# Optimization experiments

Hardware: AMD Instinct MI355X
Metric: run time of the kernel (lower is better)

## Reference

```python
"""Hybrid streaming encoder trunk: one inference step for two request groups sharing weights.

Each layer (DEPTH layers, identical structure, separate weights):
  adaLN(c) -> shift/scale/gate for two sub-layers
  mixing sub-layer: RMSNorm, modulate, ONE combined input projection D_MODEL -> D_IN whose columns are
    partitioned into  [pool channels (512) | sgu u (512) | sgu v (512)],
    mixer A: multi-scale causal average pooling (4 channel groups, trailing windows 2/4/8/16,
             cumulative-sum form) minus the token, per-group linear map, per-channel scale
    mixer B: gMLP spatial gating unit on 128-position chunks, 4 head groups, each with its own
             lower-triangular (diagonal included) 128x128 position-mixing matrix and bias
    outputs concatenated [A | B] -> ONE output projection -> gated residual add
  channel sub-layer: RMSNorm, modulate, squared-ReLU MLP (4*D_MODEL) -> gated residual add
Final RMSNorm.

Inputs:
  x_prompt   (BATCH, SEQ, D_MODEL)          first frames of new streams, positions 0..SEQ-1
  x_sample   (DEC_BATCH, DEC_SEQ, D_MODEL)  next frames, positions PAST_LEN..PAST_LEN+DEC_SEQ-1
  state_pool (DEPTH, DEC_BATCH, POOL_KEEP, POOL_WIDTH)  last 15 pooling-input rows per layer
  c_prompt   (BATCH, D_MODEL), c_sample (DEC_BATCH, D_MODEL)  conditioning vectors
  weights (leading DEPTH axis where per layer)
Output tuple:
  y_prompt             (BATCH, SEQ, D_MODEL)
  y_sample             (DEC_BATCH, DEC_SEQ, D_MODEL)
  state_pool_prompt    (DEPTH, BATCH, POOL_KEEP, POOL_WIDTH)      pooling rows left by the prompt
  state_pool_sample    (DEPTH, DEC_BATCH, POOL_KEEP, POOL_WIDTH)  updated pooling rows of the sample group
  state_sgu_v_sample   (DEPTH, DEC_BATCH, DEC_SEQ, SGU_WIDTH)     normalised v rows of the open 128-chunk
"""
import jax, jax.numpy as jnp
from jax import lax

D_MODEL = 1024
BATCH = 16
SEQ = 4096
DEPTH = 2
DEC_BATCH = 8
DEC_SEQ = 64
PAST_LEN = 4096

D_MIX = D_MODEL
POOL_WIDTH = D_MIX // 2
POOL_GROUPS = 4
POOL_GROUP_DIM = POOL_WIDTH // POOL_GROUPS
POOL_WINDOWS = (2, 4, 8, 16)
POOL_KEEP = max(POOL_WINDOWS) - 1
SGU_WIDTH = D_MIX - POOL_WIDTH
SGU_HEADS = 4
SGU_HEAD_DIM = SGU_WIDTH // SGU_HEADS
SGU_CHUNK = 128
D_IN = POOL_WIDTH + 2 * SGU_WIDTH
D_FF = 4 * D_MODEL
N_MOD = 6
EPS = 1e-6


def rms_norm(x, g):
    xf = x.astype(jnp.float32)
    y = xf * lax.rsqrt(jnp.mean(xf * xf, axis=-1, keepdims=True) + EPS)
    return (y * g.astype(jnp.float32)).astype(x.dtype)


def layer_norm(x, g, b):
    xf = x.astype(jnp.float32)
    mu = jnp.mean(xf, axis=-1, keepdims=True)
    var = jnp.mean(jnp.square(xf - mu), axis=-1, keepdims=True)
    y = (xf - mu) * lax.rsqrt(var + EPS)
    return (y * g.astype(jnp.float32) + b.astype(jnp.float32)).astype(x.dtype)


def pool_mixer(a, prev, pos0, w_pool, scale):
    """a: (B, L, POOL_WIDTH), prev: (B, POOL_KEEP, POOL_WIDTH) earlier pooling-input rows.
    Trailing mean over window w (count = frames available) minus the token, per-group linear, scale."""
    B, L, _ = a.shape
    xp = jnp.concatenate([prev.astype(a.dtype), a], axis=1)
    xf = xp.astype(jnp.float32)
    csum = jnp.concatenate([jnp.zeros((B, 1, POOL_WIDTH), jnp.float32),
                            jnp.cumsum(xf, axis=1)], axis=1)
    pos = pos0 + jnp.arange(L, dtype=jnp.int32)
    means = []
    for g, w in enumerate(POOL_WINDOWS):
        sl = slice(g * POOL_GROUP_DIM, (g + 1) * POOL_GROUP_DIM)
        hi = csum[:, POOL_KEEP + 1:, sl]
        lo = csum[:, POOL_KEEP + 1 - w:POOL_KEEP + 1 - w + L, sl]
        cnt = jnp.minimum(pos + 1, w).astype(jnp.float32)
        means.append((hi - lo) / cnt[None, :, None])
    pooled = jnp.concatenate(means, axis=-1)
    d = (pooled - a.astype(jnp.float32)).astype(a.dtype)
    d = d.reshape(B, L, POOL_GROUPS, POOL_GROUP_DIM)
    out = jnp.einsum('blgc,gcd->blgd', d, w_pool).reshape(B, L, POOL_WIDTH) * scale
    new_prev = xp[:, -POOL_KEEP:]
    return out, new_prev


def spatial_gating(u, v, w_s, b_s):
    """u, v: (B, L, SGU_WIDTH); chunks of SGU_CHUNK positions (or one open chunk of L < SGU_CHUNK).
    out = u * (tril(W_s) v + b) per head group."""
    B, L, _ = v.shape
    T = min(L, SGU_CHUNK)
    n = L // T
    mask = jnp.tril(jnp.ones((T, T), dtype=bool))
    w = jnp.where(mask[None], w_s[:, :T, :T], jnp.zeros((), w_s.dtype))
    vh = v.reshape(B, n, T, SGU_HEADS, SGU_HEAD_DIM)
    mixed = jnp.einsum('hts,bnshc->bnthc', w, vh) + b_s[:, :T].T[None, None, :, :, None]
    return u * mixed.reshape(B, L, SGU_WIDTH)


def trunk_layer(x, c, prev_pool, pos0, w_ada, b_ada, norm_mix_g, w_in, w_pool, pool_scale,
                v_norm_g, v_norm_b, w_spatial, b_spatial, w_out, norm_ffn_g, w_ff1, w_ff2):
    mod = jax.nn.silu(c) @ w_ada + b_ada
    sh1, sc1, g1, sh2, sc2, g2 = jnp.split(mod, N_MOD, axis=-1)
    h = rms_norm(x, norm_mix_g) * (1.0 + sc1[:, None]) + sh1[:, None]
    z = h @ w_in
    a = z[..., :POOL_WIDTH]
    u = jax.nn.gelu(z[..., POOL_WIDTH:POOL_WIDTH + SGU_WIDTH], approximate=False)
    v = layer_norm(jax.nn.gelu(z[..., POOL_WIDTH + SGU_WIDTH:], approximate=False), v_norm_g, v_norm_b)
    ya, new_prev = pool_mixer(a, prev_pool, pos0, w_pool, pool_scale)
    yb = spatial_gating(u, v, w_spatial, b_spatial)
    x = x + g1[:, None] * (jnp.concatenate([ya, yb], axis=-1) @ w_out)
    h2 = rms_norm(x, norm_ffn_g) * (1.0 + sc2[:, None]) + sh2[:, None]
    f = jnp.square(jax.nn.relu(h2 @ w_ff1)) @ w_ff2
    x = x + g2[:, None] * f
    return x, new_prev, v


def setup_inputs(seed: int = 0) -> dict:
    key = jax.random.key(seed)
    ks = jax.random.split(key, 20)
    f32 = jnp.float32
    nrm = lambda k, shape: jax.random.normal(k, shape, f32)
    return {
        "x_prompt": nrm(ks[0], (BATCH, SEQ, D_MODEL)),
        "x_sample": nrm(ks[1], (DEC_BATCH, DEC_SEQ, D_MODEL)),
        "state_pool": nrm(ks[2], (DEPTH, DEC_BATCH, POOL_KEEP, POOL_WIDTH)),
        "c_prompt": nrm(ks[3], (BATCH, D_MODEL)),
        "c_sample": nrm(ks[4], (DEC_BATCH, D_MODEL)),
        "w_ada": nrm(ks[5], (DEPTH, D_MODEL, N_MOD * D_MODEL)) * (0.5 * D_MODEL ** -0.5),
        "b_ada": nrm(ks[6], (DEPTH, N_MOD * D_MODEL)) * 0.02,
        "norm_mix_g": 1.0 + 0.05 * nrm(ks[7], (DEPTH, D_MODEL)),
        "w_in": nrm(ks[8], (DEPTH, D_MODEL, D_IN)) * D_MODEL ** -0.5,
        "w_pool": nrm(ks[9], (DEPTH, POOL_GROUPS, POOL_GROUP_DIM, POOL_GROUP_DIM)) * POOL_GROUP_DIM ** -0.5,
        "pool_scale": 1.0 + 0.1 * nrm(ks[10], (DEPTH, POOL_WIDTH)),
        "v_norm_g": 1.0 + 0.05 * nrm(ks[11], (DEPTH, SGU_WIDTH)),
        "v_norm_b": 0.02 * nrm(ks[12], (DEPTH, SGU_WIDTH)),
        "w_spatial": nrm(ks[13], (DEPTH, SGU_HEADS, SGU_CHUNK, SGU_CHUNK)) * SGU_CHUNK ** -0.5,
        "b_spatial": 1.0 + 0.1 * nrm(ks[14], (DEPTH, SGU_HEADS, SGU_CHUNK)),
        "w_out": nrm(ks[15], (DEPTH, D_MIX, D_MODEL)) * D_MIX ** -0.5,
        "norm_ffn_g": 1.0 + 0.05 * nrm(ks[16], (DEPTH, D_MODEL)),
        "w_ff1": nrm(ks[17], (DEPTH, D_MODEL, D_FF)) * D_MODEL ** -0.5,
        "w_ff2": nrm(ks[18], (DEPTH, D_FF, D_MODEL)) * D_FF ** -0.5,
        "final_norm_g": 1.0 + 0.05 * nrm(ks[19], (D_MODEL,)),
    }


def reference(x_prompt, x_sample, state_pool, c_prompt, c_sample, w_ada, b_ada, norm_mix_g, w_in,
              w_pool, pool_scale, v_norm_g, v_norm_b, w_spatial, b_spatial, w_out, norm_ffn_g,
              w_ff1, w_ff2, final_norm_g):
    xp, xs = x_prompt, x_sample
    pool_p, pool_s, v_s = [], [], []
    for l in range(DEPTH):
        lw = (w_ada[l], b_ada[l], norm_mix_g[l], w_in[l], w_pool[l], pool_scale[l], v_norm_g[l],
              v_norm_b[l], w_spatial[l], b_spatial[l], w_out[l], norm_ffn_g[l], w_ff1[l], w_ff2[l])
        prev0 = jnp.zeros((xp.shape[0], POOL_KEEP, POOL_WIDTH), xp.dtype)
        xp, np_p, _ = trunk_layer(xp, c_prompt, prev0, 0, *lw)
        xs, np_s, vs = trunk_layer(xs, c_sample, state_pool[l], PAST_LEN, *lw)
        pool_p.append(np_p)
        pool_s.append(np_s)
        v_s.append(vs)
    y_prompt = rms_norm(xp, final_norm_g)
    y_sample = rms_norm(xs, final_norm_g)
    state_pool_prompt = jnp.stack(pool_p, axis=0)
    state_pool_sample = jnp.stack(pool_s, axis=0)
    state_sgu_v_sample = jnp.stack(v_s, axis=0)
    return (y_prompt, y_sample, state_pool_prompt, state_pool_sample, state_sgu_v_sample)
```

## Files before the change

### kernel.hip

```cpp
#include <hip/hip_runtime.h>
#include <hip/hip_cooperative_groups.h>
#include <cstdio>
namespace cg = cooperative_groups;

#ifndef MK_SINGLE
#define MK_SINGLE 1
#endif

#define LAS __attribute__((address_space(3)))
typedef unsigned short bf16_t;
typedef short bf16x8 __attribute__((ext_vector_type(8)));
typedef short s16x4 __attribute__((ext_vector_type(4)));
typedef float f32x4 __attribute__((ext_vector_type(4)));
typedef float f32x2 __attribute__((ext_vector_type(2)));
typedef unsigned u32x4 __attribute__((ext_vector_type(4)));
typedef unsigned u32x2 __attribute__((ext_vector_type(2)));

constexpr int D = 1024, NBP = 16, SEQ = 4096, MP = NBP * SEQ, NBS = 8, DSEQ = 64, MS = NBS * DSEQ, MT = MP + MS;
constexpr int DIN = 1536, DFF = 4096, DEPTH = 2, NBT = NBP + NBS, PW = 512, SW = 512, NMOD = 6 * D;
constexpr float EPS = 1e-6f;
constexpr int NTHREADS = 512;

constexpr size_t WS_WIN_T = 0;
constexpr size_t WS_WOUT_T = WS_WIN_T + (size_t)DEPTH * DIN * D * 2;
constexpr size_t WS_W1_T = WS_WOUT_T + (size_t)DEPTH * D * D * 2;
constexpr size_t WS_W2_T = WS_W1_T + (size_t)DEPTH * DFF * D * 2;
constexpr size_t WS_WP_T = WS_W2_T + (size_t)DEPTH * DFF * D * 2;
constexpr size_t WS_WSP = WS_WP_T + (size_t)DEPTH * 4 * 128 * 128 * 2;
constexpr size_t WS_MOD = WS_WSP + (size_t)DEPTH * 4 * 128 * 128 * 2;
constexpr size_t WS_SHWIN = WS_MOD + (size_t)DEPTH * NBT * NMOD * 4;
constexpr size_t WS_SHW1 = WS_SHWIN + (size_t)DEPTH * NBT * DIN * 4;
constexpr size_t WS_SSQ1 = WS_SHW1 + (size_t)DEPTH * NBT * DFF * 4;
constexpr size_t WS_SSQ2 = WS_SSQ1 + (size_t)MT * 16 * 4;
constexpr size_t WS_STV = WS_SSQ2 + (size_t)MT * 16 * 4;
constexpr size_t WS_XG = WS_STV + (size_t)MT * 16 * 4;
constexpr size_t WS_F1 = WS_XG + (size_t)MT * D * 2;
constexpr size_t WS_A = WS_F1;
constexpr size_t WS_U = WS_A + (size_t)MT * PW * 2;
constexpr size_t WS_GV = WS_U + (size_t)MT * SW * 2;
constexpr size_t WS_CAT = WS_GV + (size_t)MT * SW * 2;
constexpr size_t WS_END = WS_F1 + (size_t)MT * DFF * 2;

constexpr size_t OUT_Y = 0;
constexpr size_t OUT_SPP = (size_t)MT * D;
constexpr size_t OUT_SPS = OUT_SPP + (size_t)DEPTH * NBP * 15 * PW;
constexpr size_t OUT_SV = OUT_SPS + (size_t)DEPTH * NBS * 15 * PW;

struct Params {
    const float* in[20];
    float* out;
    unsigned char* ws;
    int ph_lo, ph_hi;
};
enum { I_XP = 0, I_XS, I_SPOOL, I_CP, I_CS, I_WADA, I_BADA, I_GMIX, I_WIN, I_WPOOL, I_PSCALE, I_VG, I_VB, I_WSP, I_BSP, I_WOUT, I_GFFN, I_W1, I_W2, I_GFIN };

__device__ __forceinline__ unsigned cvt_pk_bf16(float lo, float hi) { unsigned r; asm volatile("v_cvt_pk_bf16_f32 %0, %1, %2" : "=v"(r) : "v"(lo), "v"(hi)); return r; }
__device__ __forceinline__ float bflo(unsigned w) { return __uint_as_float(w << 16); }
__device__ __forceinline__ float bfhi(unsigned w) { return __uint_as_float(w & 0xffff0000u); }
__device__ __forceinline__ int batch_of(int row) { return row < MP ? (row >> 12) : NBP + ((row - MP) >> 6); }
__device__ __forceinline__ f32x2 gelu_pk(f32x2 v) {
    const f32x2 av = __builtin_elementwise_abs(v), d = av * 0.2316418882f + 1.0f;
    f32x2 t; t.x = __builtin_amdgcn_rcpf(d.x); t.y = __builtin_amdgcn_rcpf(d.y);
    f32x2 q = t * 0.5307027145f + (-0.7265760135f); q = q * t + 0.7107068705f; q = q * t + (-0.142248368f); q = q * t + 0.127414796f; q = q * t;
    const f32x2 s = (v * v) * (-0.72134752044f);
    f32x2 e; e.x = __builtin_amdgcn_exp2f(s.x); e.y = __builtin_amdgcn_exp2f(s.y);
    const f32x2 m = v * (q * e), r = v - m;
    f32x2 o; o.x = v.x < 0.f ? m.x : r.x; o.y = v.y < 0.f ? m.y : r.y; return o;
}
__device__ __forceinline__ f32x4 gelu4(f32x4 v) { f32x2 a = gelu_pk((f32x2){v[0], v[1]}), b = gelu_pk((f32x2){v[2], v[3]}); return (f32x4){a.x, a.y, b.x, b.y}; }
__device__ __forceinline__ float wave_sum(float v) {
#pragma unroll
    for (int o = 32; o >= 1; o >>= 1) v += __shfl_xor(v, o);
    return v;
}
__device__ __forceinline__ float quad_row_sum(float v) { v += __shfl_xor(v, 16); v += __shfl_xor(v, 32); return v; }

namespace pg8 {
constexpr int BM = 256, BK = 64, HALF = 128, HTB = HALF * BK * 2, STAGE_BYTES = 8 * HTB, NXCD = 8, WGM = 8;
__device__ __forceinline__ int lds_byte(int r, int c) { const int st = (r >> 4) * 2 + (c >> 5), rr = r & 15, cc = c & 31, ob = rr * 64 + cc * 2; return st * 1024 + (ob ^ (((ob >> 9) & 1) << 5)); }
__device__ __forceinline__ void stage_rc(int b, int& R, int& C) { const int st = b / 1024, sb = b % 1024, swz = sb ^ (((sb >> 9) & 1) << 5); R = (st >> 1) * 16 + swz / 64; C = (st & 1) * 32 + (swz % 64) / 2; }
struct Unit { int pm, pn; };
struct Gemm { const bf16_t* A; const bf16_t* Bt; int M, N, K; };
struct StaticOrder {
    int nM, nN, nwg, G, c;
    __device__ void init(int M, int N, int G_, int c_) { nM = M / BM; nN = N / BM; nwg = nM * nN; G = G_; c = c_; }
    __device__ bool next(int i, Unit& u) const {
        const long L = (long)i * G + c; if (L >= nwg) return false;
        int wgid = (int)L; { const int q = nwg / NXCD, r = nwg % NXCD, xcd = wgid % NXCD, off = wgid / NXCD; wgid = (xcd < r ? xcd * (q + 1) : r * (q + 1) + (xcd - r) * q) + off; }
        const int nig = WGM * nN, gid = wgid / nig, fm = gid * WGM, gsz = (nM - fm) < WGM ? (nM - fm) : WGM;
        u.pm = fm + ((wgid % nig) % gsz); u.pn = (wgid % nig) / gsz; return true;
    }
};

template <class Epi>
__device__ __forceinline__ void gemm_phase(LAS unsigned char* lds, const Gemm g, const StaticOrder& S, const Epi& E) {
    int tid_ = threadIdx.x; asm volatile("" : "+v"(tid_));
    const int tid = tid_, wid = __builtin_amdgcn_readfirstlane(tid >> 6), lane = tid & 63, wr = wid >> 2, wc = wid & 3, fr = lane & 15, fq = lane >> 4;
    const int K = g.K, nt = K / BK;
    unsigned voffA[2], voffB[2];
#pragma unroll
    for (int i = 0; i < 2; ++i) { int R, C; stage_rc(tid * 16 + i * 8192, R, C); voffA[i] = (unsigned)(R * K + C) * 2u; voffB[i] = (unsigned)(R * K + C) * 2u; }
    const size_t kstep = (size_t)(BK * 2);
    const size_t hstep = (size_t)HALF * K * 2;
    const size_t tstep = 2 * hstep;
    const unsigned ldsw = (unsigned)wid * 1024u;
    const int aoff = lds_byte(wr * 64 + fr, fq * 8), boff = lds_byte(wc * 32 + fr, fq * 8);
#define PG8_SA(b, h) (((b) * 2 + (h)) * HTB)
#define PG8_SB(b, h) ((4 + (b) * 2 + (h)) * HTB)
#define PG8_STAGE(bufoff, gbase, voff) do { _Pragma("unroll") for (int _i = 0; _i < 2; ++_i) \
        __builtin_amdgcn_global_load_lds((const unsigned*)((const char*)(gbase) + (voff)[_i]), (LAS unsigned*)(lds + (bufoff) + ldsw + _i * 8192), 16, 0, 0); } while (0)
#define PG8_LDA(dst, b, h) do { _Pragma("unroll") for (int m = 0; m < 4; ++m) _Pragma("unroll") for (int k = 0; k < 2; ++k) dst[m][k] = *(const LAS bf16x8*)(lds + PG8_SA(b, h) + aoff + m * 2048 + k * 1024); } while (0)
#define PG8_LDB(dst, b, h) do { _Pragma("unroll") for (int n = 0; n < 2; ++n) _Pragma("unroll") for (int k = 0; k < 2; ++k) dst[n][k] = *(const LAS bf16x8*)(lds + PG8_SB(b, h) + boff + n * 2048 + k * 1024); } while (0)
#define PG8_MMA(ai, bj, At, Bt) do { __builtin_amdgcn_s_setprio(1); _Pragma("unroll") for (int m = 0; m < 4; ++m) _Pragma("unroll") for (int n = 0; n < 2; ++n) _Pragma("unroll") for (int k = 0; k < 2; ++k) \
        acc[ai][bj][m][n] = __builtin_amdgcn_mfma_f32_16x16x32_bf16(Bt[n][k], At[m][k], acc[ai][bj][m][n], 0, 0, 0); __builtin_amdgcn_s_setprio(0); } while (0)
#define PG8_WAIT_V(n) asm volatile("s_waitcnt vmcnt(" #n ")" ::: "memory")
#define PG8_WAIT_L(n) asm volatile("s_waitcnt lgkmcnt(" #n ")" ::: "memory")
#define PG8_BAR __builtin_amdgcn_s_barrier()
#define PG8_SCHED __builtin_amdgcn_sched_barrier(0)
    Unit cur, nxt; int ui = 0;
    if (!S.next(0, cur)) return;
    f32x4 acc[2][2][4][2];
#pragma unroll
    for (int a = 0; a < 2; ++a)
#pragma unroll
// ... 145 lines not shown
                            const unsigned co = (colb + CO[bj][n]) * 4;
                            gt[bj][n] = ldg4(gate + (size_t)b * NMOD, co);
                            if (gnext) gm[bj][n] = ldg4(gnext, co) * (ldg4(scnext + (size_t)b * NMOD, co) + 1.0f);
                            else gm[bj][n] = (f32x4){0.f, 0.f, 0.f, 0.f};
                        }
                }
            }
            if (r == 0) { ER_LOADROW(0, 0); ER_LOADROW(1, 1); }
            if (r + 2 < 8) ER_LOADROW(r + 2, (r + 2) % 3);
            float ss = 0.f;
#pragma unroll
            for (int bj = 0; bj < 2; ++bj)
#pragma unroll
                for (int n = 0; n < 2; ++n) {
                    const unsigned eo = row * D + colb + CO[bj][n];
                    const f32x4 x1 = ring[r % 3][bj][n] + gt[bj][n] * acc[ai][bj][m][n];
                    stg4(xres, eo * 4, x1);
                    ss += (x1[0] * x1[0] + x1[1] * x1[1]) + (x1[2] * x1[2] + x1[3] * x1[3]);
                    if (gnext) stg2(XG, eo * 2, pack4(x1 * gm[bj][n]));
                }
            ssr[r] = ss;
        }
#undef ER_LOADROW
#pragma unroll
        for (int r = 0; r < 8; ++r) { const float t = quad_row_sum(ssr[r]); if (fq == 0) stf1(ssq, ((rowb + (r >> 2) * 128 + (r & 3) * 16) * 16 + u.pn * 4 + wc) * 4, t); }
    }
};
struct EpiFf1 {
    const float* ssq2; const float* shw; bf16_t* F1;
    __device__ __forceinline__ void operator()(const AccT& acc, const pg8::Unit& u, int wr, int wc, int fr, int fq) const {
        const int rowu = u.pm * 256 + wr * 64;
        const unsigned colb = (unsigned)(u.pn * 256 + wc * 32 + 4 * fq), rowb = (unsigned)(rowu + fr);
#pragma unroll
        for (int ai = 0; ai < 2; ++ai) {
            const float* bias = shw + (size_t)batch_of(rowu + ai * 128) * DFF;
            f32x4 pp[4], bv[2][2];
#pragma unroll
            for (int m = 0; m < 4; ++m) pp[m] = ldg4(ssq2, ((rowb + ai * 128 + m * 16) * 16 + fq * 4) * 4);
#pragma unroll
            for (int bj = 0; bj < 2; ++bj)
#pragma unroll
                for (int n = 0; n < 2; ++n) bv[bj][n] = ldg4(bias, (colb + CO[bj][n]) * 4);
            float rstd[4];
#pragma unroll
            for (int m = 0; m < 4; ++m) { const f32x4 p = pp[m]; rstd[m] = rsqrtf(quad_row_sum((p[0] + p[1]) + (p[2] + p[3])) * (1.0f / D) + EPS); }
#pragma unroll
            for (int m = 0; m < 4; ++m) {
                const unsigned row = rowb + ai * 128 + m * 16;
#pragma unroll
                for (int bj = 0; bj < 2; ++bj)
#pragma unroll
                    for (int n = 0; n < 2; ++n) {
                        f32x4 z = acc[ai][bj][m][n] * rstd[m] + bv[bj][n];
                        z = __builtin_elementwise_max(z, (f32x4){0.f, 0.f, 0.f, 0.f}); z = z * z;
                        stg2(F1, (row * DFF + colb + CO[bj][n]) * 2, pack4(z));
                    }
            }
        }
    }
};

typedef const __attribute__((address_space(4))) Params* KArgs;
__device__ __forceinline__ KArgs kargs() { KArgs k = (KArgs)__builtin_amdgcn_kernarg_segment_ptr(); asm volatile("" : "+s"(k)); return k; }
struct Ctx {
    KArgs k;
    LAS unsigned char* lds; int tid, lane, wid, G, bx;
};

__device__ __forceinline__ void gemv24_unit(const Ctx& c, int mode, const float* vsrc, int vstride, const float* W, int ldw, int n0, const float* bias, float* out, int ldo) {
    LAS float* tbl = (LAS float*)c.lds;
    __syncthreads();
    for (int i = c.tid; i < NBT * D; i += NTHREADS) {
        const int b = i >> 10, k = i & 1023; float v;
        if (mode == 0) { const float x = b < NBP ? c.k->in[I_CP][b * D + k] : c.k->in[I_CS][(b - NBP) * D + k]; v = x / (1.0f + __expf(-x)); }
        else v = vsrc[(size_t)b * vstride + k];
        tbl[k * NBT + b] = v;
    }
    __syncthreads();
    const int ks = c.tid >> 6, j = c.tid & 63;
    float acc[NBT];
#pragma unroll
    for (int b = 0; b < NBT; ++b) acc[b] = 0.f;
    const float* wp = W + (size_t)(ks * 128) * ldw + n0 + j;
#pragma unroll 4
    for (int kk = 0; kk < 128; ++kk) {
        const float w = wp[(size_t)kk * ldw];
        const LAS f32x4* t4 = (const LAS f32x4*)(tbl + (ks * 128 + kk) * NBT);
#pragma unroll
        for (int q = 0; q < 6; ++q) { const f32x4 t = t4[q]; acc[4 * q + 0] += t[0] * w; acc[4 * q + 1] += t[1] * w; acc[4 * q + 2] += t[2] * w; acc[4 * q + 3] += t[3] * w; }
    }
    __syncthreads();
    LAS float* red = (LAS float*)c.lds;
#pragma unroll
    for (int b = 0; b < NBT; ++b) red[(ks * NBT + b) * 64 + j] = acc[b];
    __syncthreads();
    for (int o = c.tid; o < NBT * 64; o += NTHREADS) {
        const int b = o >> 6, jj = o & 63; float s = bias ? bias[n0 + jj] : 0.f;
#pragma unroll
        for (int q = 0; q < 8; ++q) s += red[(q * NBT + b) * 64 + jj];
        out[(size_t)b * ldo + n0 + jj] = s;
    }
}
__device__ __forceinline__ void transpose_unit(const Ctx& c, const float* W, int K, int N, int k0, int n0, bf16_t* Wt, const float* nscale) {
    LAS float* tile = (LAS float*)c.lds;
    __syncthreads();
    { const int r = c.tid >> 4, c4 = c.tid & 15;
#pragma unroll
      for (int i = 0; i < 2; ++i) { const int kk = r + 32 * i; const f32x4 v = *(const f32x4*)(W + (size_t)(k0 + kk) * N + n0 + c4 * 4);
          tile[kk * 65 + c4 * 4 + 0] = v[0]; tile[kk * 65 + c4 * 4 + 1] = v[1]; tile[kk * 65 + c4 * 4 + 2] = v[2]; tile[kk * 65 + c4 * 4 + 3] = v[3]; } }
    __syncthreads();
    { const int nn = c.tid >> 3, k8 = c.tid & 7; const float s = nscale ? nscale[n0 + nn] : 1.0f; float f[8];
#pragma unroll
      for (int j = 0; j < 8; ++j) f[j] = tile[(k8 * 8 + j) * 65 + nn] * s;
      u32x4 w; w.x = cvt_pk_bf16(f[0], f[1]); w.y = cvt_pk_bf16(f[2], f[3]); w.z = cvt_pk_bf16(f[4], f[5]); w.w = cvt_pk_bf16(f[6], f[7]);
      *(u32x4*)(Wt + (size_t)(n0 + nn) * K + k0 + k8 * 8) = w; }
}

constexpr int NU_MOD = DEPTH * (NMOD / 64);
constexpr int T_IN = 16 * 24, T_OUT = 16 * 16, T_F1 = 16 * 64, T_F2 = 64 * 16, T_LAYER = T_IN + T_OUT + T_F1 + T_F2;
constexpr int NU_TR = DEPTH * T_LAYER, NU_WP = DEPTH * 4 * 4, NU_WS = DEPTH * 4 * 4;
constexpr int NU_I0 = NU_MOD + NU_TR + NU_WP + NU_WS;
__device__ void phase_init0(const Ctx& c) {
    float* mod = (float*)(c.k->ws + WS_MOD);
    for (int u = c.bx; u < NU_I0; u += c.G) {
        if (u < NU_MOD) {
            const int l = u / (NMOD / 64), nb = u % (NMOD / 64);
            gemv24_unit(c, 0, nullptr, 0, c.k->in[I_WADA] + (size_t)l * D * NMOD, NMOD, nb * 64, c.k->in[I_BADA] + (size_t)l * NMOD, mod + (size_t)l * NBT * NMOD, NMOD);
        } else if (u < NU_MOD + NU_TR) {
            const int v = u - NU_MOD, l = v / T_LAYER; int r = v % T_LAYER;
            if (r < T_IN) transpose_unit(c, c.k->in[I_WIN] + (size_t)l * D * DIN, D, DIN, (r / 24) * 64, (r % 24) * 64, (bf16_t*)(c.k->ws + WS_WIN_T) + (size_t)l * DIN * D, nullptr);
            else if ((r -= T_IN) < T_OUT) transpose_unit(c, c.k->in[I_WOUT] + (size_t)l * D * D, D, D, (r / 16) * 64, (r % 16) * 64, (bf16_t*)(c.k->ws + WS_WOUT_T) + (size_t)l * D * D, nullptr);
            else if ((r -= T_OUT) < T_F1) transpose_unit(c, c.k->in[I_W1] + (size_t)l * D * DFF, D, DFF, (r / 64) * 64, (r % 64) * 64, (bf16_t*)(c.k->ws + WS_W1_T) + (size_t)l * DFF * D, nullptr);
            else { r -= T_F1; transpose_unit(c, c.k->in[I_W2] + (size_t)l * DFF * D, DFF, D, (r / 16) * 64, (r % 16) * 64, (bf16_t*)(c.k->ws + WS_W2_T) + (size_t)l * D * DFF, nullptr); }
        } else if (u < NU_MOD + NU_TR + NU_WP) {
            const int v = u - NU_MOD - NU_TR, lg = v >> 2, t = v & 3, l = lg >> 2, g = lg & 3;
            transpose_unit(c, c.k->in[I_WPOOL] + (size_t)lg * 128 * 128, 128, 128, (t >> 1) * 64, (t & 1) * 64, (bf16_t*)(c.k->ws + WS_WP_T) + (size_t)lg * 128 * 128, c.k->in[I_PSCALE] + l * PW + g * 128);
        } else {
            const int v = u - NU_MOD - NU_TR - NU_WP, lh = v >> 2, t = v & 3, t0 = (t >> 1) * 64, s0 = (t & 1) * 64;
            const int tt = t0 + (c.tid >> 3), s8 = s0 + (c.tid & 7) * 8;
            const float* src = c.k->in[I_WSP] + ((size_t)lh * 128 + tt) * 128 + s8;
            const f32x4 a = *(const f32x4*)src, b = *(const f32x4*)(src + 4);
            float f[8] = {a[0], a[1], a[2], a[3], b[0], b[1], b[2], b[3]};
#pragma unroll
            for (int j = 0; j < 8; ++j) if (s8 + j > tt) f[j] = 0.f;
            u32x4 w; w.x = cvt_pk_bf16(f[0], f[1]); w.y = cvt_pk_bf16(f[2], f[3]); w.z = cvt_pk_bf16(f[4], f[5]); w.w = cvt_pk_bf16(f[6], f[7]);
            *(u32x4*)((bf16_t*)(c.k->ws + WS_WSP) + ((size_t)lh * 128 + tt) * 128 + s8) = w;
        }
    }
}
constexpr int NU_SH_L = DIN / 64 + DFF / 64;
__device__ void phase_init1(const Ctx& c) {
    const float* mod = (const float*)(c.k->ws + WS_MOD);
    for (int u = c.bx; u < DEPTH * NU_SH_L; u += c.G) {
        const int l = u / NU_SH_L, r = u % NU_SH_L;
        const float* ml = mod + (size_t)l * NBT * NMOD;
        if (r < DIN / 64) gemv24_unit(c, 1, ml + 0 * D, NMOD, c.k->in[I_WIN] + (size_t)l * D * DIN, DIN, r * 64, nullptr, (float*)(c.k->ws + WS_SHWIN) + (size_t)l * NBT * DIN, DIN);
        else gemv24_unit(c, 1, ml + 3 * D, NMOD, c.k->in[I_W1] + (size_t)l * D * DFF, DFF, (r - DIN / 64) * 64, nullptr, (float*)(c.k->ws + WS_SHW1) + (size_t)l * NBT * DFF, DFF);
    }
    bf16_t* XG = (bf16_t*)(c.k->ws + WS_XG); float* ssq1 = (float*)(c.k->ws + WS_SSQ1);
    const float* gm = c.k->in[I_GMIX];
    for (int rg = c.bx; rg < MT / 32; rg += c.G) {
        const int rowb = rg * 32 + c.wid * 4, b = batch_of(rowb);
        const float* sc = mod + (size_t)b * NMOD + 1 * D;
        f32x4 x[4][4], gmul[4];
#pragma unroll
        for (int r = 0; r < 4; ++r) { const int row = rowb + r;
            const float* xr = row < MP ? c.k->in[I_XP] + (size_t)row * D : c.k->in[I_XS] + (size_t)(row - MP) * D;
#pragma unroll
            for (int i = 0; i < 4; ++i) x[r][i] = *(const f32x4*)(xr + i * 256 + c.lane * 4); }
#pragma unroll
        for (int i = 0; i < 4; ++i) { const int k = i * 256 + c.lane * 4; gmul[i] = *(const f32x4*)(gm + k) * (*(const f32x4*)(sc + k) + 1.0f); }
#pragma unroll
        for (int r = 0; r < 4; ++r) {
            float ss = 0.f;
#pragma unroll
            for (int i = 0; i < 4; ++i) { const f32x4 v = x[r][i]; ss += (v[0] * v[0] + v[1] * v[1]) + (v[2] * v[2] + v[3] * v[3]);
                *(u32x2*)(XG + (size_t)(rowb + r) * D + i * 256 + c.lane * 4) = pack4(v * gmul[i]); }
            ss = wave_sum(ss);
            if (c.lane < 16) ssq1[(size_t)(rowb + r) * 16 + c.lane] = c.lane == 0 ? ss : 0.f;
        }
    }
}
constexpr int TP = 272;
__device__ __forceinline__ void unpack8(u32x4 v, float* f) { f[0] = bflo(v.x); f[1] = bfhi(v.x); f[2] = bflo(v.y); f[3] = bfhi(v.y); f[4] = bflo(v.z); f[5] = bfhi(v.z); f[6] = bflo(v.w); f[7] = bfhi(v.w); }
__device__ __forceinline__ u32x4 pack8(const float* f) { u32x4 w; w.x = cvt_pk_bf16(f[0], f[1]); w.y = cvt_pk_bf16(f[2], f[3]); w.z = cvt_pk_bf16(f[4], f[5]); w.w = cvt_pk_bf16(f[6], f[7]); return w; }
__device__ void phase_mixer(const Ctx& c, int l) {
    LAS unsigned char* tA = c.lds; LAS unsigned char* tB = c.lds + 128 * TP; LAS unsigned char* tX = c.lds + 256 * TP;
    unsigned char* ws = c.k->ws; float* outp = c.k->out;
    const bf16_t* Ab = (const bf16_t*)(ws + WS_A); const bf16_t* Ub = (const bf16_t*)(ws + WS_U); const bf16_t* GVb = (const bf16_t*)(ws + WS_GV);
    bf16_t* CAT = (bf16_t*)(ws + WS_CAT); const float* stv = (const float*)(ws + WS_STV);
    const bf16_t* WpT = (const bf16_t*)(ws + WS_WP_T) + (size_t)l * 4 * 128 * 128;
    const bf16_t* Wsp = (const bf16_t*)(ws + WS_WSP) + (size_t)l * 4 * 128 * 128;
    const int lane = c.lane, wid = c.wid, i15 = lane & 15, kq = lane >> 4, c8 = c.tid & 15, r0 = c.tid >> 4;
    constexpr int NCH = MP / 128 + NBS;
    for (int u = c.bx; u < NCH * 8; u += c.G) {
        const int ct = u >> 3, j = u & 7;
        const bool samp = ct >= MP / 128;
        const int sb = ct - MP / 128;
        const int row0 = samp ? MP + sb * DSEQ : ct * 128, nrows = samp ? DSEQ : 128, bm = samp ? NBP + sb : (ct >> 5), tseq0 = samp ? SEQ : (ct & 31) * 128;
        const int ntb = nrows >> 4;
        bf16_t* const cbase = CAT + (size_t)row0 * D + (j < 4 ? j * 128 : 512 + (j - 4) * 128) + 16 * wid + 4 * kq;
        __syncthreads();
        if (j < 4) {
            const int g = j, w = 2 << g;
            {
                u32x4 wv[4], xv[5];
#pragma unroll
                for (int i = 0; i < 4; ++i) wv[i] = *(const u32x4*)(WpT + ((size_t)g * 128 + r0 + 32 * i) * 128 + c8 * 8);
                const bf16_t* ap = Ab + (size_t)row0 * PW + g * 128 + c8 * 8;
#pragma unroll
                for (int i = 0; i < 5; ++i) {
                    const int rr = r0 + 32 * i, t = rr - 15;
                    xv[i] = (u32x4){0u, 0u, 0u, 0u};
                    if (rr < 143 && t < nrows) {
                        if (t >= 0 || (!samp && tseq0 > 0)) xv[i] = *(const u32x4*)(ap + (ptrdiff_t)t * PW);
                        else if (samp) { const float* sp = c.k->in[I_SPOOL] + (((size_t)l * NBS + sb) * 15 + rr) * PW + g * 128 + c8 * 8;
                            const f32x4 p0 = *(const f32x4*)sp, p1 = *(const f32x4*)(sp + 4);
                            xv[i].x = cvt_pk_bf16(p0[0], p0[1]); xv[i].y = cvt_pk_bf16(p0[2], p0[3]); xv[i].z = cvt_pk_bf16(p1[0], p1[1]); xv[i].w = cvt_pk_bf16(p1[2], p1[3]); }
                    }
                }
#pragma unroll
                for (int i = 0; i < 4; ++i) *(LAS u32x4*)(tB + (r0 + 32 * i) * TP + c8 * 16) = wv[i];
#pragma unroll
                for (int i = 0; i < 5; ++i) { const int rr = r0 + 32 * i; if (rr < 143) *(LAS u32x4*)(tX + rr * TP + c8 * 16) = xv[i]; }
            }
            __syncthreads();
#pragma unroll 1
            for (int i = 0; i < 4; ++i) {
                const int t = r0 + 32 * i;
                if (t < nrows) {
                    const LAS unsigned char* xp0 = tX + (t + 15) * TP + c8 * 16;
                    float a0[8], s[8], tmp[8];
                    unpack8(*(const LAS u32x4*)xp0, a0);
#pragma unroll
                    for (int k = 0; k < 8; ++k) s[k] = a0[k];
#pragma unroll 2
                    for (int jj = 1; jj < w; ++jj) { unpack8(*(const LAS u32x4*)(xp0 - jj * TP), tmp);
#pragma unroll
                        for (int k = 0; k < 8; ++k) s[k] += tmp[k]; }
                    const int pos1 = tseq0 + t + 1; const float inv = 1.0f / (float)(pos1 < w ? pos1 : w);
                    float dd[8];
#pragma unroll
                    for (int k = 0; k < 8; ++k) dd[k] = s[k] * inv - a0[k];
                    *(LAS u32x4*)(tA + t * TP + c8 * 16) = pack8(dd);
                    float* so = nullptr;
                    if (!samp && (ct & 31) == 31 && t >= 113) so = outp + OUT_SPP + (((size_t)l * NBP + bm) * 15 + (t - 113)) * PW + g * 128 + c8 * 8;
                    if (samp && t >= 49) so = outp + OUT_SPS + (((size_t)l * NBS + sb) * 15 + (t - 49)) * PW + g * 128 + c8 * 8;
                    if (so) { *(f32x4*)so = (f32x4){a0[0], a0[1], a0[2], a0[3]}; *(f32x4*)(so + 4) = (f32x4){a0[4], a0[5], a0[6], a0[7]}; }
                }
            }
            __syncthreads();
            f32x4 acc[8];
#pragma unroll
            for (int tb = 0; tb < 8; ++tb) acc[tb] = (f32x4){0.f, 0.f, 0.f, 0.f};
#pragma unroll
            for (int kk = 0; kk < 4; ++kk) {
                const bf16x8 bf = *(const LAS bf16x8*)(tB + (16 * wid + i15) * TP + kk * 64 + kq * 16);
#pragma unroll
                for (int tb = 0; tb < 8; ++tb) if (tb < ntb) {
                    const bf16x8 af = *(const LAS bf16x8*)(tA + (16 * tb + i15) * TP + kk * 64 + kq * 16);
                    acc[tb] = __builtin_amdgcn_mfma_f32_16x16x32_bf16(bf, af, acc[tb], 0, 0, 0); }
            }
#pragma unroll
            for (int tb = 0; tb < 8; ++tb) if (tb < ntb) *(u32x2*)(cbase + (size_t)(16 * tb + i15) * D) = pack4(acc[tb]);
        } else {
            const int h = j - 4;
            u32x2 uu[8]; float bsv[8];
            {
                u32x4 wv[4], gvv[4]; float sv[4];
#pragma unroll
                for (int i = 0; i < 4; ++i) wv[i] = *(const u32x4*)(Wsp + ((size_t)h * 128 + r0 + 32 * i) * 128 + c8 * 8);
#pragma unroll
                for (int i = 0; i < 4; ++i) {
                    const int sr = r0 + 32 * i; gvv[i] = (u32x4){0u, 0u, 0u, 0u}; sv[i] = 0.f;
                    if (sr < nrows) { const int row = row0 + sr; gvv[i] = *(const u32x4*)(GVb + (size_t)row * SW + h * 128 + c8 * 8); sv[i] = stv[(size_t)row * 16 + c8]; }
                }
                const float* vg = c.k->in[I_VG] + l * SW + h * 128 + c8 * 8; const float* vb = c.k->in[I_VB] + l * SW + h * 128 + c8 * 8;
                const f32x4 g0 = *(const f32x4*)vg, g1 = *(const f32x4*)(vg + 4), b0 = *(const f32x4*)vb, b1 = *(const f32x4*)(vb + 4);
#pragma unroll
// ... 123 lines not shown
                float* dst = stv + (size_t)(MP + sb * DSEQ + c.tid) * 16;
                *(f32x2*)(dst + ((n0 - 1024) >> 7) * 2) = (f32x2){a, b};
                if (n0 == 1024) { *(f32x4*)(dst + 8) = (f32x4){0.f, 0.f, 0.f, 0.f}; *(f32x4*)(dst + 12) = (f32x4){0.f, 0.f, 0.f, 0.f}; }
            }
        }
    }
};
struct EpiResS {
    const float* xs; const float* xres_in; float* xres; const float* gate; const float* gnext; const float* scnext; bf16_t* XG; float* ssq;
    __device__ __forceinline__ void operator()(const Ctx& c, const f32x4 (&acc)[4], int sb, int n0, LAS float* red) const {
        const int i15 = c.lane & 15, kq = c.lane >> 4, b = NBP + sb;
        const unsigned rowb = (unsigned)(MP + sb * DSEQ + i15), col = (unsigned)(n0 + 16 * c.wid + 4 * kq);
        const float* const xin = xres_in ? xres_in : xs - (size_t)MP * D;
        f32x4 xv[4];
#pragma unroll
        for (int tb = 0; tb < 4; ++tb) xv[tb] = ldg4(xin, ((rowb + 16 * tb) * D + col) * 4);
        const f32x4 gt = ldg4(gate + (size_t)b * NMOD, col * 4);
        f32x4 gm = (f32x4){0.f, 0.f, 0.f, 0.f};
        if (gnext) gm = ldg4(gnext, col * 4) * (ldg4(scnext + (size_t)b * NMOD, col * 4) + 1.0f);
        float ss[4];
#pragma unroll
        for (int tb = 0; tb < 4; ++tb) {
            const unsigned eo = (rowb + 16 * tb) * D + col;
            const f32x4 x1 = xv[tb] + gt * acc[tb];
            stg4(xres, eo * 4, x1);
            ss[tb] = (x1[0] * x1[0] + x1[1] * x1[1]) + (x1[2] * x1[2] + x1[3] * x1[3]);
            if (gnext) stg2(XG, eo * 2, pack4(x1 * gm));
        }
#pragma unroll
        for (int tb = 0; tb < 4; ++tb) { const float a = quad_row_sum(ss[tb]); if (kq == 0) red[c.wid * 64 + 16 * tb + i15] = a; }
        __syncthreads();
        if (c.tid < 64) {
            float a = 0.f;
#pragma unroll
            for (int w = 0; w < 8; ++w) a += red[w * 64 + c.tid];
            float* dst = ssq + (size_t)(MP + sb * DSEQ + c.tid) * 16;
            dst[n0 >> 7] = a;
            if (n0 == 0) { *(f32x4*)(dst + 8) = (f32x4){0.f, 0.f, 0.f, 0.f}; *(f32x4*)(dst + 12) = (f32x4){0.f, 0.f, 0.f, 0.f}; }
        }
    }
};
struct EpiFf1S {
    const float* ssq2; const float* shw; bf16_t* F1;
    __device__ __forceinline__ void operator()(const Ctx& c, const f32x4 (&acc)[4], int sb, int n0, LAS float* red) const {
        const int i15 = c.lane & 15, kq = c.lane >> 4;
        const unsigned rowb = (unsigned)(MP + sb * DSEQ + i15), col = (unsigned)(n0 + 16 * c.wid + 4 * kq);
        f32x4 pp[4];
#pragma unroll
        for (int tb = 0; tb < 4; ++tb) pp[tb] = ldg4(ssq2, ((rowb + 16 * tb) * 16 + kq * 4) * 4);
        const f32x4 bv = ldg4(shw + (size_t)(NBP + sb) * DFF, col * 4);
#pragma unroll
        for (int tb = 0; tb < 4; ++tb) {
            const f32x4 p = pp[tb]; const float rstd = rsqrtf(quad_row_sum((p[0] + p[1]) + (p[2] + p[3])) * (1.0f / D) + EPS);
            f32x4 z = acc[tb] * rstd + bv;
            z = __builtin_elementwise_max(z, (f32x4){0.f, 0.f, 0.f, 0.f}); z = z * z;
            stg2(F1, ((rowb + 16 * tb) * DFF + col) * 2, pack4(z));
        }
    }
};
__device__ void phase_final(const Ctx& c) {
    const float* ssq1 = (const float*)(c.k->ws + WS_SSQ1); const float* gf = c.k->in[I_GFIN];
    f32x4 g[4];
#pragma unroll
    for (int i = 0; i < 4; ++i) g[i] = *(const f32x4*)(gf + i * 256 + c.lane * 4);
    for (int rg = c.bx; rg < MT / 32; rg += c.G) {
        const int rowb = rg * 32 + c.wid * 4;
        float* xr = c.k->out + OUT_Y + (size_t)rowb * D;
        f32x4 x[4][4];
        float p = ssq1[(size_t)rowb * 16 + c.lane];
#pragma unroll
        for (int r = 0; r < 4; ++r)
#pragma unroll
            for (int i = 0; i < 4; ++i) x[r][i] = *(const f32x4*)(xr + r * D + i * 256 + c.lane * 4);
        p += __shfl_xor(p, 1); p += __shfl_xor(p, 2); p += __shfl_xor(p, 4); p += __shfl_xor(p, 8);
#pragma unroll
        for (int r = 0; r < 4; ++r) {
            const float rstd = rsqrtf(__shfl(p, 16 * r) * (1.0f / D) + EPS);
#pragma unroll
            for (int i = 0; i < 4; ++i) *(f32x4*)(xr + r * D + i * 256 + c.lane * 4) = x[r][i] * rstd * g[i];
        }
    }
}

constexpr int NPHASE = 2 + 5 * DEPTH + 1;
__global__ void __launch_bounds__(NTHREADS, 2) mk_fwd(Params p) {
    __shared__ __attribute__((aligned(16))) unsigned char shm[pg8::STAGE_BYTES];
    cg::grid_group grid = cg::this_grid();
    Ctx c;
    c.k = kargs(); c.lds = (LAS unsigned char*)shm;
    c.tid = threadIdx.x; c.lane = c.tid & 63; c.wid = __builtin_amdgcn_readfirstlane(c.tid >> 6); c.G = gridDim.x; c.bx = blockIdx.x;
#ifndef PHMASK
#define PHMASK 0xffff
#endif
#define PHON(k) ((PHMASK >> (k)) & 1)
#ifndef DUPMASK
#define DUPMASK 0
#endif
#define DUPN(k) (((DUPMASK >> (k)) & 1) ? 2 : 1)
    for (int ph = p.ph_lo; ph < p.ph_hi; ++ph) {
        { int t_ = threadIdx.x; asm volatile("" : "+v"(t_)); c.tid = t_; c.lane = t_ & 63; c.wid = __builtin_amdgcn_readfirstlane(t_ >> 6); c.k = kargs(); }
        unsigned char* ws = c.k->ws;
        const float* mod = (const float*)(ws + WS_MOD);
        if (ph == 0) { for (int r_ = 0; r_ < DUPN(0); ++r_) phase_init0(c); }
        else if (ph == 1) { for (int r_ = 0; r_ < DUPN(1); ++r_) phase_init1(c); }
        else if (ph == NPHASE - 1) { if (PHON(7)) phase_final(c); }
        else {
            const int l = (ph - 2) / 5, s = (ph - 2) % 5;
            const float* modl = mod + (size_t)l * NBT * NMOD;
            pg8::StaticOrder S;
            if (s == 0 && PHON(2)) {
                pg8::Gemm g{(const bf16_t*)(ws + WS_XG), (const bf16_t*)(ws + WS_WIN_T) + (size_t)l * DIN * D, MP, DIN, D}; S.init(MP, DIN, c.G, c.bx);
                { EpiInS Es{(const float*)(ws + WS_SSQ1), (const float*)(ws + WS_SHWIN) + (size_t)l * NBT * DIN, (bf16_t*)(ws + WS_A), (bf16_t*)(ws + WS_U), (bf16_t*)(ws + WS_GV), (float*)(ws + WS_STV)};
                  sample_gemm<EpiInS>(c, g.A, D, g.Bt, D, DIN, D, Es); }
                EpiIn E{(const float*)(ws + WS_SSQ1), (const float*)(ws + WS_SHWIN) + (size_t)l * NBT * DIN, (bf16_t*)(ws + WS_A), (bf16_t*)(ws + WS_U), (bf16_t*)(ws + WS_GV), (float*)(ws + WS_STV)};
                for (int r_ = 0; r_ < DUPN(2); ++r_) pg8::gemm_phase<EpiIn>(c.lds, g, S, E);
            } else if (s == 1 && PHON(3)) {
                for (int r_ = 0; r_ < DUPN(3); ++r_) phase_mixer(c, l);
            } else if (s == 2 && PHON(4)) {
                pg8::Gemm g{(const bf16_t*)(ws + WS_CAT), (const bf16_t*)(ws + WS_WOUT_T) + (size_t)l * D * D, MP, D, D}; S.init(MP, D, c.G, c.bx);
                { EpiResS Es{c.k->in[I_XS], l == 0 ? nullptr : c.k->out + OUT_Y, c.k->out + OUT_Y, modl + 2 * D, c.k->in[I_GFFN] + l * D, modl + 4 * D, (bf16_t*)(ws + WS_XG), (float*)(ws + WS_SSQ2)};
                  sample_gemm<EpiResS>(c, g.A, D, g.Bt, D, D, D, Es); }
                EpiRes E{c.k->in[I_XP], c.k->in[I_XS], l == 0 ? nullptr : c.k->out + OUT_Y, c.k->out + OUT_Y, modl + 2 * D, c.k->in[I_GFFN] + l * D, modl + 4 * D, (bf16_t*)(ws + WS_XG), (float*)(ws + WS_SSQ2)};
                pg8::gemm_phase<EpiRes>(c.lds, g, S, E);
            } else if (s == 3 && PHON(5)) {
                pg8::Gemm g{(const bf16_t*)(ws + WS_XG), (const bf16_t*)(ws + WS_W1_T) + (size_t)l * DFF * D, MP, DFF, D}; S.init(MP, DFF, c.G, c.bx);
                { EpiFf1S Es{(const float*)(ws + WS_SSQ2), (const float*)(ws + WS_SHW1) + (size_t)l * NBT * DFF, (bf16_t*)(ws + WS_F1)};
                  sample_gemm<EpiFf1S>(c, g.A, D, g.Bt, D, DFF, D, Es); }
                EpiFf1 E{(const float*)(ws + WS_SSQ2), (const float*)(ws + WS_SHW1) + (size_t)l * NBT * DFF, (bf16_t*)(ws + WS_F1)};
                for (int r_ = 0; r_ < DUPN(5); ++r_) pg8::gemm_phase<EpiFf1>(c.lds, g, S, E);
            } else if (s == 4 && PHON(6)) {
                pg8::Gemm g{(const bf16_t*)(ws + WS_F1), (const bf16_t*)(ws + WS_W2_T) + (size_t)l * D * DFF, MP, D, DFF}; S.init(MP, D, c.G, c.bx);
                const bool more = (l + 1 < DEPTH);
                { EpiResS Es{c.k->in[I_XS], c.k->out + OUT_Y, c.k->out + OUT_Y, modl + 5 * D, more ? c.k->in[I_GMIX] + (l + 1) * D : nullptr, mod + (size_t)(more ? l + 1 : l) * NBT * NMOD + 1 * D,
                             (bf16_t*)(ws + WS_XG), (float*)(ws + WS_SSQ1)};
                  sample_gemm<EpiResS>(c, g.A, DFF, g.Bt, DFF, D, DFF, Es); }
                EpiRes E{c.k->in[I_XP], c.k->in[I_XS], c.k->out + OUT_Y, c.k->out + OUT_Y, modl + 5 * D, more ? c.k->in[I_GMIX] + (l + 1) * D : nullptr, mod + (size_t)(more ? l + 1 : l) * NBT * NMOD + 1 * D,
                         (bf16_t*)(ws + WS_XG), (float*)(ws + WS_SSQ1)};
                pg8::gemm_phase<EpiRes>(c.lds, g, S, E);
            }
        }
        if (ph + 1 < p.ph_hi) grid.sync();
    }
}

extern "C" void kernel_launch(void* const* d_in, const int* in_sizes, int n_in, void* d_out, int out_size, void* d_ws, size_t ws_size, hipStream_t stream) {
    static int grid_blocks = 0;
    if (!grid_blocks) {
        int dev = 0, cus = 0, per_cu = 0;
        hipGetDevice(&dev);
        hipDeviceGetAttribute(&cus, hipDeviceAttributeMultiprocessorCount, dev);
        hipOccupancyMaxActiveBlocksPerMultiprocessor(&per_cu, mk_fwd, NTHREADS, 0);
        if (per_cu < 1) per_cu = 1;
        if (per_cu > 1) per_cu = 1;
        grid_blocks = cus * per_cu;
        if (n_in != 20 || ws_size < WS_END) fprintf(stderr, "kernel_launch: unexpected n_in %d / ws_size %zu (need %zu)\n", n_in, ws_size, (size_t)WS_END);
    }
    Params p{};
    for (int i = 0; i < 20; ++i) p.in[i] = (const float*)d_in[i];
    p.out = (float*)d_out; p.ws = (unsigned char*)d_ws;
#if MK_SINGLE
    p.ph_lo = 0; p.ph_hi = NPHASE;
    { void* args[] = {&p};
      hipError_t e = hipLaunchCooperativeKernel((void*)mk_fwd, dim3(grid_blocks), dim3(NTHREADS), args, 0, stream);
      if (e != hipSuccess) fprintf(stderr, "cooperative launch failed: %s (grid %d)\n", hipGetErrorString(e), grid_blocks); }
#else
    for (int ph = 0; ph < NPHASE; ++ph) {
        p.ph_lo = ph; p.ph_hi = ph + 1;
        void* args[] = {&p};
        hipError_t e = hipLaunchCooperativeKernel((void*)mk_fwd, dim3(grid_blocks), dim3(NTHREADS), args, 0, stream);
        if (e != hipSuccess) { fprintf(stderr, "cooperative launch failed: %s (grid %d, phase %d)\n", hipGetErrorString(e), grid_blocks, ph); break; }
    }
#endif
}
```

Baseline: 4.376 ms.

## Replace cooperative grid sync with hierarchical per-XCD atomic barrier

Adds a two-level barrier in workspace memory: blocks first gather on a counter for their own XCD, then one leader per XCD meets at a top-level counter, and release is done through per-XCD generation words. This replaces grid.sync between phases after the first, aiming to cut cross-die atomic traffic on barriers. The change also raises the gemv inner-loop unroll from 4 to 8 and rotates the mixer's work-unit index so the group assignment shifts every 256 units. It adds a memset per launch and a spin timeout fallback, and its correctness relies on hand-written fences and on reading the XCC id register.

```diff
diff --git a/kernel.hip b/kernel.hip
--- a/kernel.hip
+++ b/kernel.hip
@@ -39,7 +39,9 @@
 constexpr size_t WS_U = WS_A + (size_t)MT * PW * 2;
 constexpr size_t WS_GV = WS_U + (size_t)MT * SW * 2;
 constexpr size_t WS_CAT = WS_GV + (size_t)MT * SW * 2;
-constexpr size_t WS_END = WS_F1 + (size_t)MT * DFF * 2;
+constexpr size_t WS_BAR = WS_F1 + (size_t)MT * DFF * 2;
+constexpr size_t WS_BAR_BYTES = 16384;
+constexpr size_t WS_END = WS_BAR + WS_BAR_BYTES;
 
 constexpr size_t OUT_Y = 0;
 constexpr size_t OUT_SPP = (size_t)MT * D;
@@ -351,7 +353,7 @@
 #pragma unroll
     for (int b = 0; b < NBT; ++b) acc[b] = 0.f;
     const float* wp = W + (size_t)(ks * 128) * ldw + n0 + j;
-#pragma unroll 4
+#pragma unroll 8
     for (int kk = 0; kk < 128; ++kk) {
         const float w = wp[(size_t)kk * ldw];
         const LAS f32x4* t4 = (const LAS f32x4*)(tbl + (ks * 128 + kk) * NBT);
@@ -463,7 +465,7 @@
     const int lane = c.lane, wid = c.wid, i15 = lane & 15, kq = lane >> 4, c8 = c.tid & 15, r0 = c.tid >> 4;
     constexpr int NCH = MP / 128 + NBS;
     for (int u = c.bx; u < NCH * 8; u += c.G) {
-        const int ct = u >> 3, j = u & 7;
+        const int ct = u >> 3, j = (u + (u >> 8)) & 7;
         const bool samp = ct >= MP / 128;
         const int sb = ct - MP / 128;
         const int row0 = samp ? MP + sb * DSEQ : ct * 128, nrows = samp ? DSEQ : 128, bm = samp ? NBP + sb : (ct >> 5), tseq0 = samp ? SEQ : (ct & 31) * 128;
@@ -753,10 +755,82 @@
     }
 }
 
+#define XB_TMO      128
+#define XB_XCNT(j)  (256  + 64 * (j))
+#define XB_XSUB(j)  (1280 + 64 * (j))
+#define XB_XGEN(j)  (2304 + 64 * (j))
+#define XB_TOP      3328
+#define XB_TOPGEN   3392
+#define XCD_BAR_WORDS 3456
+#define XB_SPIN_CAP (1u << 18)
+
+__device__ __forceinline__ unsigned xb_ld(unsigned* p)              { return __hip_atomic_load(p, __ATOMIC_RELAXED, __HIP_MEMORY_SCOPE_AGENT); }
+__device__ __forceinline__ unsigned xb_add(unsigned* p, unsigned v) { return __hip_atomic_fetch_add(p, v, __ATOMIC_RELAXED, __HIP_MEMORY_SCOPE_AGENT); }
+__device__ __forceinline__ unsigned xb_xcc_id() { return (unsigned)__builtin_amdgcn_s_getreg((3 << 11) | 20) & 0xFu; }
+#define XB_SPIN(cond, bar) do { unsigned _sp = 0; while (cond) { __builtin_amdgcn_s_sleep(1); \
+    if ((++_sp & 255u) == 0u) { if (xb_ld(&(bar)[XB_TMO])) break; if (_sp > XB_SPIN_CAP) { atomicAdd(&(bar)[XB_TMO], 1u); break; } } } } while (0)
+
+struct XcdBarrier {
+    unsigned* bar; unsigned x;
+    volatile LAS unsigned* st;
+};
+
+__device__ __forceinline__ XcdBarrier xcd_barrier_post(unsigned* bar, volatile LAS unsigned* st) {
+    XcdBarrier b; b.bar = bar; b.x = xb_xcc_id(); b.st = st;
+    if (threadIdx.x == 0) (void)xb_add(&bar[XB_XCNT(b.x)], 1u);
+    return b;
+}
+__device__ __forceinline__ void xcd_barrier_complete(unsigned* bar, unsigned x, unsigned& nloc, unsigned& nx) {
+    const unsigned G = gridDim.x * gridDim.y * gridDim.z;
+    unsigned sum, cnt, mine, sp = 0u;
+    for (;;) {
+        sum = 0u; cnt = 0u; mine = 0u;
+#pragma unroll
+        for (unsigned j = 0; j < 16; ++j) { const unsigned c = xb_ld(&bar[XB_XCNT(j)]); sum += c; cnt += (c > 0u) ? 1u : 0u; mine = (j == x) ? c : mine; }
+        if (sum == G) break;
+        __builtin_amdgcn_s_sleep(1);
+        if ((++sp & 255u) == 0u) { if (xb_ld(&bar[XB_TMO])) break; if (sp > XB_SPIN_CAP) { atomicAdd(&bar[XB_TMO], 1u); break; } }
+    }
+    nloc = mine > 0u ? mine : 1u; nx = cnt > 0u ? cnt : 1u;
+}
+
+__device__ __forceinline__ void xcd_barrier(const XcdBarrier& b) {
+    asm volatile("s_waitcnt vmcnt(0)" ::: "memory");
+    __syncthreads();
+    if (threadIdx.x == 0) {
+        unsigned* bar = b.bar;
+        __builtin_amdgcn_s_waitcnt(0);
+        unsigned nloc = b.st[0], nx = b.st[1];
+        if (nloc == 0u) { xcd_barrier_complete(bar, b.x, nloc, nx); b.st[0] = nloc; b.st[1] = nx; }
+        const unsigned old = xb_add(&bar[XB_XSUB(b.x)], 1u);
+        const unsigned gen = old / nloc;
+        if (old + 1u == (gen + 1u) * nloc) {
+            __builtin_amdgcn_fence(__ATOMIC_RELEASE, "agent");
+            asm volatile("s_waitcnt vmcnt(0)" ::: "memory");
+            const unsigned og = xb_add(&bar[XB_TOP], 1u);
+            const unsigned tg = og / nx;
+            if (og + 1u == (tg + 1u) * nx) xb_add(&bar[XB_TOPGEN], 1u);
+            else XB_SPIN(xb_ld(&bar[XB_TOPGEN]) == tg, bar);
+            __builtin_amdgcn_fence(__ATOMIC_ACQUIRE, "agent");
+            xb_add(&bar[XB_XGEN(b.x)], 1u);
+            asm volatile("s_waitcnt vmcnt(0)" ::: "memory");
+        } else {
+            XB_SPIN(xb_ld(&bar[XB_XGEN(b.x)]) == gen, bar);
+            __builtin_amdgcn_fence(__ATOMIC_ACQUIRE, "agent");
+            asm volatile("s_waitcnt vmcnt(0)" ::: "memory");
+        }
+    }
+    __syncthreads();
+}
+
+
 constexpr int NPHASE = 2 + 5 * DEPTH + 1;
 __global__ void __launch_bounds__(NTHREADS, 2) mk_fwd(Params p) {
-    __shared__ __attribute__((aligned(16))) unsigned char shm[pg8::STAGE_BYTES];
+    __shared__ __attribute__((aligned(16))) unsigned char shm[pg8::STAGE_BYTES + 16];
     cg::grid_group grid = cg::this_grid();
+    if (threadIdx.x < 4) ((LAS unsigned*)((LAS unsigned char*)shm + pg8::STAGE_BYTES))[threadIdx.x] = 0u;
+    __syncthreads();
+    XcdBarrier xbar = xcd_barrier_post((unsigned*)(p.ws + WS_BAR), (volatile LAS unsigned*)((LAS unsigned char*)shm + pg8::STAGE_BYTES));
     Ctx c;
     c.k = kargs(); c.lds = (LAS unsigned char*)shm;
     c.tid = threadIdx.x; c.lane = c.tid & 63; c.wid = __builtin_amdgcn_readfirstlane(c.tid >> 6); c.G = gridDim.x; c.bx = blockIdx.x;
@@ -810,7 +884,7 @@
                 pg8::gemm_phase<EpiRes>(c.lds, g, S, E);
             }
         }
-        if (ph + 1 < p.ph_hi) grid.sync();
+        if (ph + 1 < p.ph_hi) { if (ph == p.ph_lo) grid.sync(); else xcd_barrier(xbar); }
     }
 }
 
@@ -830,6 +904,7 @@
     for (int i = 0; i < 20; ++i) p.in[i] = (const float*)d_in[i];
     p.out = (float*)d_out; p.ws = (unsigned char*)d_ws;
 #if MK_SINGLE
+    (void)hipMemsetAsync((unsigned char*)d_ws + WS_BAR, 0, WS_BAR_BYTES, stream);
     p.ph_lo = 0; p.ph_hi = NPHASE;
     { void* args[] = {&p};
       hipError_t e = hipLaunchCooperativeKernel((void*)mk_fwd, dim3(grid_blocks), dim3(NTHREADS), args, 0, stream);
```

After: 4.144 ms. 5.3% less time.
